# Kernel tuning notes

Hardware: AMD Instinct MI355X
Metric: run time of the kernel (lower is better)

## Reference

```python
import math
import jax
import jax.numpy as jnp
from jax import lax

D_MODEL = 1024
BATCH = 8
SEQ = 2048
DEPTH = 4

GRID_W = 64
CTX_LEN = 256
N_MIXERS = 4
N_CYCLES = DEPTH // N_MIXERS
Q_BLOCK = 128
ROPE_THETA = 10000.0
NORM_EPS = 1e-6
NEG_INF = -1e30

A_HEADS = 8
A_HEAD_DIM = 64
B_HEADS = 16
B_KV_HEADS = 4
B_HEAD_DIM = 64
B_WINDOW = 128
C_HEADS = 8
C_Q_RANK = 384
C_KV_RANK = 256
C_NOPE_DIM = 128
C_ROPE_DIM = 64
C_V_DIM = 128
D_HEADS = 8
D_KV_HEADS = 4
D_HEAD_DIM = 128
D_FF = 2816
CONV_W = 3


def rms_norm(x, g):
    xf = x.astype(jnp.float32)
    y = xf * lax.rsqrt(jnp.mean(xf * xf, axis=-1, keepdims=True) + NORM_EPS)
    return (y * g.astype(jnp.float32)).astype(x.dtype)


def modulate(x, g, shift, scale):
    return rms_norm(x, g) * (1.0 + scale) + shift


def axial_rope_tables(n_tokens, rot_dim):
    n_rows = n_tokens // GRID_W
    rows = jnp.repeat(jnp.arange(n_rows, dtype=jnp.float32), GRID_W)
    cols = jnp.tile(jnp.arange(GRID_W, dtype=jnp.float32), n_rows)
    n_freq = rot_dim // 4
    inv_freq = ROPE_THETA ** (-jnp.arange(n_freq, dtype=jnp.float32) / n_freq)
    ang = jnp.concatenate([rows[:, None] * inv_freq, cols[:, None] * inv_freq], axis=-1)
    return jnp.cos(ang), jnp.sin(ang)


def apply_rope(x, cos, sin):
    x1, x2 = jnp.split(x, 2, axis=-1)
    c = cos[:, None, :].astype(x.dtype)
    s = sin[:, None, :].astype(x.dtype)
    return jnp.concatenate([x1 * c - x2 * s, x1 * s + x2 * c], axis=-1)


def sweep_query_blocks(fn, q):
    b, s = q.shape[:2]
    nb = s // Q_BLOCK
    qb = jnp.moveaxis(q.reshape(b, nb, Q_BLOCK, *q.shape[2:]), 1, 0)
    out = lax.map(lambda a: fn(a[0], a[1]), (jnp.arange(nb), qb))
    return jnp.moveaxis(out, 0, 1).reshape(b, s, *out.shape[3:])


def gqa_attend(q, k, v, scale, mask=None, sink=None):
    b, nq, h, dh = q.shape
    hkv = k.shape[2]
    g = h // hkv
    qg = q.reshape(b, nq, hkv, g, dh)
    s = jnp.einsum('bqhgd,bkhd->bhgqk', qg, k).astype(jnp.float32) * scale
    if mask is not None:
        s = jnp.where(mask, s, NEG_INF)
    if sink is None:
        p = jax.nn.softmax(s, axis=-1)
    else:
        sink_col = jnp.broadcast_to(sink.astype(jnp.float32).reshape(1, hkv, g, 1, 1), s.shape[:-1] + (1,))
        p = jax.nn.softmax(jnp.concatenate([s, sink_col], axis=-1), axis=-1)[..., :-1]
    o = jnp.einsum('bhgqk,bkhd->bqhgd', p.astype(v.dtype), v)
    return o.reshape(b, nq, h, v.shape[-1])


def merge_heads(o, w_o):
    return o.reshape(o.shape[0], o.shape[1], -1) @ w_o


def mixer_diff(h_ctx, h_lat, layer_idx, need_ctx, w_qkv, w_o, lq1, lk1, lq2, lk2, subln_g):
    lambda_init = 0.8 - 0.6 * math.exp(-0.3 * layer_idx)
    f32 = jnp.float32
    lam = (jnp.exp(jnp.sum(lq1.astype(f32) * lk1.astype(f32)))
           - jnp.exp(jnp.sum(lq2.astype(f32) * lk2.astype(f32))) + lambda_init)
    scale = A_HEAD_DIM ** -0.5

    def project(h):
        b, s, _ = h.shape
        q, k, v = jnp.split(h @ w_qkv, 3, axis=-1)
        return (q.reshape(b, s, 2 * A_HEADS, A_HEAD_DIM),
                k.reshape(b, s, 2 * A_HEADS, A_HEAD_DIM),
                v.reshape(b, s, A_HEADS, 2 * A_HEAD_DIM))

    def attend(q, k, v):
        s = jnp.einsum('bqhd,bkhd->bhqk', q, k).astype(jnp.float32) * scale
        p = jax.nn.softmax(s, axis=-1)
        p = p.reshape(p.shape[0], A_HEADS, 2, p.shape[2], p.shape[3])
        diff = p[:, :, 0] - lam * p[:, :, 1]
        o = jnp.einsum('bhqk,bkhd->bqhd', diff.astype(v.dtype), v)
        return rms_norm(o, subln_g) * (1.0 - lambda_init)

    qc, kc, vc = project(h_ctx)
    ql, kl, vl = project(h_lat)
    cos, sin = axial_rope_tables(h_lat.shape[1], A_HEAD_DIM)
    ql, kl = apply_rope(ql, cos, sin), apply_rope(kl, cos, sin)
    k_all = jnp.concatenate([kc, kl], axis=1)
    v_all = jnp.concatenate([vc, vl], axis=1)
    ol = sweep_query_blocks(lambda i, qb: attend(qb, k_all, v_all), ql)
    oc = merge_heads(attend(qc, kc, vc), w_o) if need_ctx else None
    return oc, merge_heads(ol, w_o)


def mixer_window(h_ctx, h_lat, need_ctx, w_qkv, w_o, sink):
    nq, nkv = B_HEADS * B_HEAD_DIM, B_KV_HEADS * B_HEAD_DIM
    scale = B_HEAD_DIM ** -0.5

    def project(h):
        b, s, _ = h.shape
        q, k, v = jnp.split(h @ w_qkv, [nq, nq + nkv], axis=-1)
        return (q.reshape(b, s, B_HEADS, B_HEAD_DIM),
                k.reshape(b, s, B_KV_HEADS, B_HEAD_DIM),
                v.reshape(b, s, B_KV_HEADS, B_HEAD_DIM))

    qc, kc, vc = project(h_ctx)
    ql, kl, vl = project(h_lat)
    n_lat = h_lat.shape[1]
    cos, sin = axial_rope_tables(n_lat, B_HEAD_DIM)
    ql, kl = apply_rope(ql, cos, sin), apply_rope(kl, cos, sin)
    pad = ((0, 0), (B_WINDOW, B_WINDOW), (0, 0), (0, 0))
    kl_pad, vl_pad = jnp.pad(kl, pad), jnp.pad(vl, pad)
    span = Q_BLOCK + 2 * B_WINDOW
    ctx_mask = jnp.ones((Q_BLOCK, kc.shape[1]), dtype=bool)

    def block(i, qb):
        start = i * Q_BLOCK
        kw = lax.dynamic_slice_in_dim(kl_pad, start, span, axis=1)
        vw = lax.dynamic_slice_in_dim(vl_pad, start, span, axis=1)
        q_pos = start + jnp.arange(Q_BLOCK)
        k_pos = start - B_WINDOW + jnp.arange(span)
        band = (jnp.abs(q_pos[:, None] - k_pos[None, :]) <= B_WINDOW) & (k_pos >= 0) & (k_pos < n_lat)
        mask = jnp.concatenate([ctx_mask, band], axis=1)
        return gqa_attend(qb, jnp.concatenate([kc, kw], axis=1), jnp.concatenate([vc, vw], axis=1),
                          scale, mask=mask, sink=sink)

    ol = sweep_query_blocks(block, ql)
    oc = merge_heads(gqa_attend(qc, kc, vc, scale, sink=sink), w_o) if need_ctx else None
    return oc, merge_heads(ol, w_o)


def mixer_mla(h_ctx, h_lat, need_ctx, w_down, q_norm_g, kv_norm_g, w_uq, w_ukv, w_o):
    scale = (C_NOPE_DIM + C_ROPE_DIM) ** -0.5

    def project(h, rope):
        b, s, _ = h.shape
        cq, ckv, k_rope = jnp.split(h @ w_down, [C_Q_RANK, C_Q_RANK + C_KV_RANK], axis=-1)
        q = (rms_norm(cq, q_norm_g) @ w_uq).reshape(b, s, C_HEADS, C_NOPE_DIM + C_ROPE_DIM)
        kv = (rms_norm(ckv, kv_norm_g) @ w_ukv).reshape(b, s, C_HEADS, C_NOPE_DIM + C_V_DIM)
        q_nope, q_rope = jnp.split(q, [C_NOPE_DIM], axis=-1)
        k_nope, v = jnp.split(kv, [C_NOPE_DIM], axis=-1)
        k_rope = k_rope[:, :, None, :]
        if rope is not None:
            q_rope = apply_rope(q_rope, *rope)
            k_rope = apply_rope(k_rope, *rope)
        q = jnp.concatenate([q_nope, q_rope], axis=-1)
        k = jnp.concatenate([k_nope, jnp.broadcast_to(k_rope, (b, s, C_HEADS, C_ROPE_DIM))], axis=-1)
        return q, k, v

    qc, kc, vc = project(h_ctx, None)
    ql, kl, vl = project(h_lat, axial_rope_tables(h_lat.shape[1], C_ROPE_DIM))
    k_all = jnp.concatenate([kc, kl], axis=1)
    v_all = jnp.concatenate([vc, vl], axis=1)
    ol = sweep_query_blocks(lambda i, qb: gqa_attend(qb, k_all, v_all, scale), ql)
    oc = merge_heads(gqa_attend(qc, kc, vc, scale), w_o) if need_ctx else None
    return oc, merge_heads(ol, w_o)


def mixer_qknorm(h_ctx, h_lat, need_ctx, w_qkv, q_norm_g, k_norm_g, w_o):
    nq, nkv = D_HEADS * D_HEAD_DIM, D_KV_HEADS * D_HEAD_DIM
    scale = D_HEAD_DIM ** -0.5

    def project(h):
        b, s, _ = h.shape
        q, k, v = jnp.split(h @ w_qkv, [nq, nq + nkv], axis=-1)
        q = rms_norm(q.reshape(b, s, D_HEADS, D_HEAD_DIM), q_norm_g)
        k = rms_norm(k.reshape(b, s, D_KV_HEADS, D_HEAD_DIM), k_norm_g)
        return q, k, v.reshape(b, s, D_KV_HEADS, D_HEAD_DIM)

    qc, kc, vc = project(h_ctx)
    ql, kl, vl = project(h_lat)
    cos, sin = axial_rope_tables(h_lat.shape[1], D_HEAD_DIM)
    ql, kl = apply_rope(ql, cos, sin), apply_rope(kl, cos, sin)
    k_all = jnp.concatenate([kc, kl], axis=1)
    v_all = jnp.concatenate([vc, vl], axis=1)
    ol = sweep_query_blocks(lambda i, qb: gqa_attend(qb, k_all, v_all, scale), ql)
    oc = merge_heads(gqa_attend(qc, kc, vc, scale), w_o) if need_ctx else None
    return oc, merge_heads(ol, w_o)


def conv_ffn(h, w_up, conv_w, conv_b, w_down):
    s = h.shape[1]
    u = h @ w_up
    half = CONV_W // 2
    u_pad = jnp.pad(u, ((0, 0), (half, half), (0, 0)))
    y = conv_b
    for j in range(CONV_W):
        y = y + u_pad[:, j:j + s] * conv_w[j]
    a, g = jnp.split(y, 2, axis=-1)
    return (jax.nn.silu(a) * g) @ w_down


def setup_inputs(seed: int = 0) -> dict:
    key = jax.random.key(seed)
    ks = iter(jax.random.split(key, 40))

    def nrm(shape, scale):
        return jax.random.normal(next(ks), shape, jnp.float32) * scale

    def gain(shape):
        return 1.0 + nrm(shape, 0.02)

    D, L, R = D_MODEL, DEPTH, N_CYCLES
    a_width = 2 * A_HEADS * A_HEAD_DIM
    return {
        'x': nrm((BATCH, SEQ, D), 1.0),
        'c': nrm((BATCH, D), 1.0),
        'ctx': nrm((BATCH, CTX_LEN, D), 1.0),
        'c_ctx': nrm((D,), 1.0),
        'ada_w': nrm((L, D, 6 * D), 0.5 * D ** -0.5),
        'ada_b': nrm((L, 6 * D), 0.01),
        'norm1_g': gain((L, D)),
        'norm2_g': gain((L, D)),
        'ffn_up': nrm((L, D, 2 * D_FF), D ** -0.5),
        'ffn_conv_w': nrm((L, CONV_W, 2 * D_FF), CONV_W ** -0.5),
        'ffn_conv_b': nrm((L, 2 * D_FF), 0.01),
        'ffn_down': nrm((L, D_FF, D), D_FF ** -0.5),
        'a_w_qkv': nrm((R, D, 3 * a_width), D ** -0.5),
        'a_w_o': nrm((R, a_width, D), a_width ** -0.5),
        'a_lambda_q1': nrm((R, A_HEAD_DIM), 0.1),
        'a_lambda_k1': nrm((R, A_HEAD_DIM), 0.1),
        'a_lambda_q2': nrm((R, A_HEAD_DIM), 0.1),
        'a_lambda_k2': nrm((R, A_HEAD_DIM), 0.1),
        'a_subln_g': gain((R, 2 * A_HEAD_DIM)),
        'b_w_qkv': nrm((R, D, (B_HEADS + 2 * B_KV_HEADS) * B_HEAD_DIM), D ** -0.5),
        'b_w_o': nrm((R, B_HEADS * B_HEAD_DIM, D), (B_HEADS * B_HEAD_DIM) ** -0.5),
        'b_sink': nrm((R, B_HEADS), 0.5),
        'c_w_down': nrm((R, D, C_Q_RANK + C_KV_RANK + C_ROPE_DIM), D ** -0.5),
        'c_q_norm_g': gain((R, C_Q_RANK)),
        'c_kv_norm_g': gain((R, C_KV_RANK)),
        'c_w_uq': nrm((R, C_Q_RANK, C_HEADS * (C_NOPE_DIM + C_ROPE_DIM)), C_Q_RANK ** -0.5),
        'c_w_ukv': nrm((R, C_KV_RANK, C_HEADS * (C_NOPE_DIM + C_V_DIM)), C_KV_RANK ** -0.5),
        'c_w_o': nrm((R, C_HEADS * C_V_DIM, D), (C_HEADS * C_V_DIM) ** -0.5),
        'd_w_qkv': nrm((R, D, (D_HEADS + 2 * D_KV_HEADS) * D_HEAD_DIM), D ** -0.5),
        'd_q_norm_g': gain((R, D_HEAD_DIM)),
# ... rest of the reference not shown
```

## Files before the change

kernel.hip:

```cpp
#include <hip/hip_runtime.h>
#include <hip/hip_cooperative_groups.h>
#include <cstdio>
#include <cstring>
namespace cg = cooperative_groups;

#ifndef REF_ATTN
#define REF_ATTN 0
#endif
#ifndef MULTI_LAUNCH
#define MULTI_LAUNCH 0
#endif

typedef unsigned short u16;
using bf16x8 = __attribute__((ext_vector_type(8))) short;
using f32x16 = __attribute__((ext_vector_type(16))) float;
using u32x4 = __attribute__((ext_vector_type(4))) unsigned;
using u32x2 = __attribute__((ext_vector_type(2))) unsigned;
using f32x4 = __attribute__((ext_vector_type(4))) float;
using f32x2 = __attribute__((ext_vector_type(2))) float;
#define DI __device__ __forceinline__
DI int threadIdx_x_raw() { return (int)__builtin_amdgcn_workitem_id_x(); }

constexpr int DM = 1024, NBATCH = 8, SEQ = 2048, CTXL = 256, TPB = 2304, T = 18432, DFF = 2816;
constexpr int NTHR = 512;
// ... 156 lines not shown
  }
  __syncthreads();
  if (ok_item) {
    for (int i = t; i < 576; i += 256) {
      int c = i & 63;
      float v = red[i] + red[576 + i] + red[1152 + i] + red[1728 + i] + p.ada_b[layer * 6144 + n0 + c];
      p.MOD[((size_t)layer * 9 + (i >> 6)) * 6144 + n0 + c] = v;
    }
  }
  __syncthreads();
}

DI void sincos_acc(float ang, float& c, float& s) {
  float k = rintf(ang * 0.15915494309189535f);
  float x = fmaf(-k, 6.28318548202514648f, ang);
  x = fmaf(-k, -1.7484555e-7f, x);
  c = __cosf(x); s = __sinf(x);
}

DI void rope_item(const Params& p, int item) {
  int e = item * NTHR + tidx();
  if (e < 65536) {
    int pos = e >> 5, i = e & 31;
    int f = i & 15; float posv = (i < 16) ? (float)(pos >> 6) : (float)(pos & 63);
    float inv = exp2f(-(float)f / 16.f * 13.287712379549449f);
    float c, s; sincos_acc(posv * inv, c, s);
    p.rope64[e] = c; p.rope64[65536 + e] = s;
  } else {
    e -= 65536;
    int pos = e >> 6, i = e & 63;
    int f = i & 31; float posv = (i < 32) ? (float)(pos >> 6) : (float)(pos & 63);
    float inv = exp2f(-(float)f / 32.f * 13.287712379549449f);
    float c, s; sincos_acc(posv * inv, c, s);
    p.rope128[e] = c; p.rope128[131072 + e] = s;
  }
}

DI void prologue(const Params& p, char* smem) {
  const int n_mod2 = 48, n_rope = 384;
  const int G = gridDim.x;
#pragma unroll 1
  for (int i = blockIdx.x; i < n_mod2; i += G) mod_item2(p, 2 * i + (tidx() >> 8), true, smem);
  const int nconv0 = p.ltile[1];
  const int nct2 = (nconv0 + 3) >> 2;
  int start = (blockIdx.x + G - (n_mod2 % G)) % G;
#pragma unroll 1
  for (int i = start; i < nct2; i += G) convert_tiles(p, 4 * i, nconv0, smem);
#pragma unroll 1
  for (int i = blockIdx.x; i < n_rope; i += G) rope_item(p, i);
}

DI void norm_phase(const Params& p, int layer, int which  , bool lat_only) {
  const int lane = tidx() & 63, wave = tidx() >> 6;
  const int nrows = lat_only ? NBATCH * SEQ : T;
  const float* g = (which ? p.norm2_g : p.norm1_g) + layer * DM;
#pragma unroll 1
  for (int it = blockIdx.x; it * 16 < nrows; it += gridDim.x) {
    f32x4 v[2][4];
    int tt[2];
#pragma unroll
    for (int u = 0; u < 2; ++u) {
      int ri = it * 16 + wave * 2 + u;
      tt[u] = lat_only ? lat_token(ri) : ri;
      const float* xr = (layer == 0 && which == 0) ? xrow(p, tt[u]) : (const float*)rrow(p, tt[u]);
#pragma unroll
      for (int q = 0; q < 2; ++q) {
        v[u][2 * q] = *(const f32x4*)(xr + q * 512 + lane * 8);
        v[u][2 * q + 1] = *(const f32x4*)(xr + q * 512 + lane * 8 + 4);
      }
    }
#pragma unroll
    for (int u = 0; u < 2; ++u) {
      const int t = tt[u];
      const float* md = p.MOD + ((size_t)layer * 9 + modrow(t)) * 6144 + which * 3072;
      float ss = 0;
#pragma unroll
      for (int q = 0; q < 4; ++q) ss += v[u][q][0] * v[u][q][0] + v[u][q][1] * v[u][q][1] + v[u][q][2] * v[u][q][2] + v[u][q][3] * v[u][q][3];
      ss = wave_sum(ss);
      const float rstd = rsqrtf(ss * (1.f / DM) + EPS);
#pragma unroll
      for (int q = 0; q < 2; ++q) {
        const int cidx = q * 512 + lane * 8;
        unsigned w[4];
#pragma unroll
        for (int e = 0; e < 2; ++e) {
          const f32x4 gg = *(const f32x4*)(g + cidx + 4 * e);
          const f32x4 sh = *(const f32x4*)(md + cidx + 4 * e);
          const f32x4 sc = *(const f32x4*)(md + 1024 + cidx + 4 * e);
          const f32x4 y = v[u][2 * q + e] * rstd * gg * (sc + 1.f) + sh;
          w[2 * e] = pack2(y[0], y[1]); w[2 * e + 1] = pack2(y[2], y[3]);
        }
        *(u32x4*)(p.H + (size_t)t * DM + cidx) = u32x4{w[0], w[1], w[2], w[3]};
      }
    }
  }
}

DI void final_phase(const Params& p) {
  const int lane = tidx() & 63, wave = tidx() >> 6;
#pragma unroll 1
  for (int it = blockIdx.x; it * 8 < NBATCH * SEQ; it += gridDim.x) {
    int ri = it * 8 + wave;
    float* xr = p.out + (size_t)ri * DM;
    float4 v[4]; float ss = 0;
#pragma unroll
    for (int q = 0; q < 4; ++q) {
      v[q] = *(const float4*)(xr + q * 256 + lane * 4);
      ss += v[q].x * v[q].x + v[q].y * v[q].y + v[q].z * v[q].z + v[q].w * v[q].w;
    }
    ss = wave_sum(ss);
    float rstd = rsqrtf(ss * (1.f / DM) + EPS);
#pragma unroll
    for (int q = 0; q < 4; ++q) {
      int cidx = q * 256 + lane * 4;
      float4 gg = *(const float4*)(p.final_g + cidx);
      float4 o = {v[q].x * rstd * gg.x, v[q].y * rstd * gg.y, v[q].z * rstd * gg.z, v[q].w * rstd * gg.w};
      *(float4*)(xr + cidx) = o;
    }
  }
}

DI int swz128(int row, int chunk) { return row * 128 + ((chunk ^ ((row >> 1) & 7)) << 4); }


DI void mma_ktile(f32x16 (&acc)[4][2], unsigned a0, unsigned a1, unsigned a2, unsigned a3, unsigned b0, unsigned b1, unsigned b2, unsigned b3) {
  u32x4 f0, f1, f2, f3, f4, f5, f6, f7, f8, f9;
  asm volatile(
      "ds_read_b128 %8, %18 offset:0\n\t"
      "ds_read_b128 %9, %18 offset:4096\n\t"
      "ds_read_b128 %10, %18 offset:8192\n\t"
      "ds_read_b128 %11, %18 offset:12288\n\t"
      "ds_read_b128 %16, %22 offset:0\n\t"
      "ds_read_b128 %17, %22 offset:4096\n\t"
      "ds_read_b128 %12, %19 offset:0\n\t"
      "ds_read_b128 %13, %19 offset:4096\n\t"
      "ds_read_b128 %14, %19 offset:8192\n\t"
      "ds_read_b128 %15, %19 offset:12288\n\t"
      "s_waitcnt lgkmcnt(4)\n\t"
      "v_mfma_f32_32x32x16_bf16 %0, %8, %16, %0\n\t"
      "v_mfma_f32_32x32x16_bf16 %2, %9, %16, %2\n\t"
      "v_mfma_f32_32x32x16_bf16 %4, %10, %16, %4\n\t"
      "v_mfma_f32_32x32x16_bf16 %6, %11, %16, %6\n\t"
      "ds_read_b128 %16, %23 offset:0\n\t"
      "v_mfma_f32_32x32x16_bf16 %1, %8, %17, %1\n\t"
      "v_mfma_f32_32x32x16_bf16 %3, %9, %17, %3\n\t"
      "v_mfma_f32_32x32x16_bf16 %5, %10, %17, %5\n\t"
      "v_mfma_f32_32x32x16_bf16 %7, %11, %17, %7\n\t"
      "ds_read_b128 %17, %23 offset:4096\n\t"
      "ds_read_b128 %8, %20 offset:0\n\t"
      "ds_read_b128 %9, %20 offset:4096\n\t"
      "ds_read_b128 %10, %20 offset:8192\n\t"
      "ds_read_b128 %11, %20 offset:12288\n\t"
      "s_waitcnt lgkmcnt(5)\n\t"
      "v_mfma_f32_32x32x16_bf16 %0, %12, %16, %0\n\t"
      "v_mfma_f32_32x32x16_bf16 %2, %13, %16, %2\n\t"
// ... 108 lines not shown
  if (nx.Ap != nullptr) {
    const int prow_ = tid & 255;
    const bool isb = tid >= 256;
    const char* pp = isb ? (const char*)(nx.Bp + (long)prow_ * ldb) : (const char*)(nx.Ap + (long)prow_ * lda);
    if (isb || (prow_ >= nx.vlo && prow_ < nx.vhi)) {
      asm volatile("global_load_dword %0, %1, off\n\tglobal_load_dword %0, %1, off offset:128" : "=&v"(pf0) : "v"(pp) : "memory");
    }
  }
  pre();
  if (BND) {
    float* bnd = (float*)(smem + BND_OFF);
#pragma unroll
    for (int j = 0; j < 2; ++j) {
      const int col = wn * 64 + j * 32 + (lane & 31);
      if (h == 0) bnd[(2 * wm) * 256 + col] = acc[0][j][0];
      else bnd[(2 * wm + 1) * 256 + col] = acc[3][j][15];
    }
  }
#pragma unroll
  for (int q = 0; q < 2; ++q) {
    if (wm == q) {
#pragma unroll
      for (int i = 0; i < 4; ++i)
#pragma unroll
        for (int j = 0; j < 2; ++j)
#pragma unroll
          for (int r = 0; r < 16; ++r) {
            int rl = i * 32 + (r & 3) + 8 * (r >> 2) + 4 * h;
            int col = wn * 64 + j * 32 + (lane & 31);
            sC[rl * CLD + col] = acc[i][j][r];
          }
    }
    __syncthreads();
    epi(sC, q);
    __syncthreads();
  }
  asm volatile("s_waitcnt vmcnt(0)" :: "v"(pf0) : "memory");
}

DI void epi_store(const float* sC, int q, u16* dst, long ldd, const float* rowscale  , f32x4 cs) {
  const int lane = tidx() & 63, wave = tidx() >> 6;
#pragma unroll
  for (int rr = 0; rr < 16; ++rr) {
    const int lr = wave * 16 + rr, R = q * 128 + lr;
    f32x4 v = *(const f32x4*)(sC + lr * CLD + lane * 4);
    const float rs = rowscale ? rowscale[R] : 1.f;
    v = v * rs * cs;
    *(u32x2*)(dst + R * ldd + lane * 4) = u32x2{pack2(v[0], v[1]), pack2(v[2], v[3])};
  }
}

DI void epi_rope64(const Params& p, const float* sC, int q, u16* dst, long ldd, int tok0, int ropemask, const float* rowscale) {
  const int lane = tidx() & 63, wave = tidx() >> 6;
  const int g = lane >> 4, j = lane & 15;
  const int c1 = g * 64 + 2 * j, c2 = c1 + 32;
  const int r0 = tok0 % TPB;
  const bool rot = (r0 >= CTXL) && ((ropemask >> g) & 1);
#pragma unroll
  for (int hb = 0; hb < 2; ++hb) {
    float2 cs[8], sn[8];
    if (rot) {
#pragma unroll
      for (int rr = 0; rr < 8; ++rr) {
        const int pos = r0 - CTXL + q * 128 + wave * 16 + hb * 8 + rr;
        cs[rr] = *(const float2*)(p.rope64 + pos * 32 + 2 * j);
        sn[rr] = *(const float2*)(p.rope64 + 65536 + pos * 32 + 2 * j);
      }
    }
#pragma unroll
    for (int rr = 0; rr < 8; ++rr) {
      const int lr = wave * 16 + hb * 8 + rr, R = q * 128 + lr;
      const float rs = rowscale ? rowscale[R] : 1.f;
      float2 x1 = *(const float2*)(sC + lr * CLD + c1), x2 = *(const float2*)(sC + lr * CLD + c2);
      x1.x *= rs; x1.y *= rs; x2.x *= rs; x2.y *= rs;
      if (rot) {
        float a0 = x1.x * cs[rr].x - x2.x * sn[rr].x, a1 = x1.y * cs[rr].y - x2.y * sn[rr].y;
        float b0 = x1.x * sn[rr].x + x2.x * cs[rr].x, b1 = x1.y * sn[rr].y + x2.y * cs[rr].y;
        x1.x = a0; x1.y = a1; x2.x = b0; x2.y = b1;
      }
      *(unsigned*)(dst + R * ldd + c1) = pack2(x1.x, x1.y);
      *(unsigned*)(dst + R * ldd + c2) = pack2(x2.x, x2.y);
    }
  }
}

DI void epi_qknorm128(const Params& p, const float* sC, int q, u16* dst, long ldd, int tok0, const float* gvec) {
  const int lane = tidx() & 63, wave = tidx() >> 6;
  const int hd = lane >> 5, j = lane & 31;
  const int c1 = hd * 128 + 2 * j, c2 = c1 + 64;
  const int r0 = tok0 % TPB;
  const bool lat = r0 >= CTXL;
  const float2 g1 = *(const float2*)(gvec + 2 * j), g2 = *(const float2*)(gvec + 64 + 2 * j);
#pragma unroll
  for (int hb = 0; hb < 2; ++hb) {
    float2 cs[8], sn[8];
    if (lat) {
#pragma unroll
      for (int rr = 0; rr < 8; ++rr) {
        const int pos = r0 - CTXL + q * 128 + wave * 16 + hb * 8 + rr;
        cs[rr] = *(const float2*)(p.rope128 + pos * 64 + 2 * j);
        sn[rr] = *(const float2*)(p.rope128 + 131072 + pos * 64 + 2 * j);
      }
    }
#pragma unroll
    for (int rr = 0; rr < 8; ++rr) {
      const int lr = wave * 16 + hb * 8 + rr, R = q * 128 + lr;
      float2 x1 = *(const float2*)(sC + lr * CLD + c1), x2 = *(const float2*)(sC + lr * CLD + c2);
      float ss = x1.x * x1.x + x1.y * x1.y + x2.x * x2.x + x2.y * x2.y;
      ss += __shfl_xor(ss, 1); ss += __shfl_xor(ss, 2); ss += __shfl_xor(ss, 4); ss += __shfl_xor(ss, 8); ss += __shfl_xor(ss, 16);
      const float rstd = rsqrtf(ss * (1.f / 128.f) + EPS);
      x1.x *= rstd * g1.x; x1.y *= rstd * g1.y; x2.x *= rstd * g2.x; x2.y *= rstd * g2.y;
      if (lat) {
        float a0 = x1.x * cs[rr].x - x2.x * sn[rr].x, a1 = x1.y * cs[rr].y - x2.y * sn[rr].y;
        float b0 = x1.x * sn[rr].x + x2.x * cs[rr].x, b1 = x1.y * sn[rr].y + x2.y * cs[rr].y;
        x1.x = a0; x1.y = a1; x2.x = b0; x2.y = b1;
      }
      *(unsigned*)(dst + R * ldd + c1) = pack2(x1.x, x1.y);
      *(unsigned*)(dst + R * ldd + c2) = pack2(x2.x, x2.y);
    }
  }
}

DI void resid_load(const float* Rsrc, int q, int col0, f32x4 (&rv)[16]) {
  const int lane = tidx() & 63, wave = tidx() >> 6;
  const float* R = Rsrc + col0 + lane * 4 + (size_t)(q * 128 + wave * 16) * DM;
#pragma unroll
  for (int rr = 0; rr < 16; ++rr) rv[rr] = *(const f32x4*)(R + (size_t)rr * DM);
}
DI void epi_resid(const Params& p, const float* Rsrc, const float* sC, int q, int tok0, int col0, f32x4 g, f32x4 (&rv)[16]) {
  const int lane = tidx() & 63, wave = tidx() >> 6;
  float* R = rrow(p, tok0) + col0 + lane * 4 + (size_t)(q * 128 + wave * 16) * DM;
#pragma unroll
  for (int rr = 0; rr < 16; ++rr) {
    const f32x4 c = *(const f32x4*)(sC + (wave * 16 + rr) * CLD + lane * 4);
    *(f32x4*)(R + (size_t)rr * DM) = rv[rr] + g * c;
  }
  if (q < 1) resid_load(Rsrc, q + 1, col0, rv);
}

struct ConvW { float2 wa0, wa1, wa2, ba, wg0, wg1, wg2, bg; };
DI void conv_load(const Params& p, int layer, int nt, ConvW& w) {
  const int lane = tidx() & 63;
  const int j0 = nt * 128;
  const float* cw = p.conv_w + (size_t)layer * 3 * 5632;
  const float* cb = p.conv_b + (size_t)layer * 5632;
  const int ca = j0 + 2 * lane, cg_ = DFF + j0 + 2 * lane;
  w.wa0 = *(const float2*)(cw + ca); w.wa1 = *(const float2*)(cw + 5632 + ca); w.wa2 = *(const float2*)(cw + 2 * 5632 + ca); w.ba = *(const float2*)(cb + ca);
  w.wg0 = *(const float2*)(cw + cg_); w.wg1 = *(const float2*)(cw + 5632 + cg_); w.wg2 = *(const float2*)(cw + 2 * 5632 + cg_); w.bg = *(const float2*)(cb + cg_);
}
DI void epi_convgate(const Params& p, const float* sC, const float* bnd, int q, int tokbase, int pos0, int L, int seam, int nt, const ConvW& w) {
  const int lane = tidx() & 63, wave = tidx() >> 6;
  const int j0 = nt * 128;
  const float2 wa0 = w.wa0, wa1 = w.wa1, wa2 = w.wa2, ba = w.ba, wg0 = w.wg0, wg1 = w.wg1, wg2 = w.wg2, bg = w.bg;
#pragma unroll 1
  for (int hb = 0; hb < 2; ++hb) {
    const int lr0 = wave * 16 + hb * 8;
    float2 va[10], vg[10];
#pragma unroll
    for (int k = 0; k < 10; ++k) {
      const int lrk = lr0 - 1 + k;
      const float* rowp = lrk < 0 ? bnd + (2 * q - 1) * 256 : (lrk > 127 ? bnd + (2 * q + 2) * 256 : sC + lrk * CLD);
      va[k] = *(const float2*)(rowp + 2 * lane); vg[k] = *(const float2*)(rowp + 128 + 2 * lane);
    }
#pragma unroll
    for (int k = 0; k < 8; ++k) {
      const int R = q * 128 + lr0 + k;
      const int pos = pos0 + R;
      if (R == 0 || R == 255 || pos >= L) continue;
      f32x2 pa = {va[k].x, va[k].y}, pg = {vg[k].x, vg[k].y}, na = {va[k + 2].x, va[k + 2].y}, ng = {vg[k + 2].x, vg[k + 2].y};
      const f32x2 ca2 = {va[k + 1].x, va[k + 1].y}, cg2 = {vg[k + 1].x, vg[k + 1].y};
      if (pos == seam) { pa = f32x2{0.f, 0.f}; pg = f32x2{0.f, 0.f}; }
      if (pos + 1 == seam) { na = f32x2{0.f, 0.f}; ng = f32x2{0.f, 0.f}; }
// ... 464 lines not shown
      "s_waitcnt lgkmcnt(5)\n\t"
      "v_mfma_f32_32x32x16_bf16 %0, %4, %9, %0\n\t"
      "s_waitcnt lgkmcnt(4)\n\t"
      "v_mfma_f32_32x32x16_bf16 %1, %5, %9, %1\n\t"
      "s_waitcnt lgkmcnt(3)\n\t"
      "v_mfma_f32_32x32x16_bf16 %0, %6, %10, %0\n\t"
      "s_waitcnt lgkmcnt(2)\n\t"
      "v_mfma_f32_32x32x16_bf16 %1, %7, %10, %1\n\t"
      "s_waitcnt lgkmcnt(1)\n\t"
      "v_mfma_f32_32x32x16_bf16 %0, %2, %11, %0\n\t"
      "s_waitcnt lgkmcnt(0)\n\t"
      "v_mfma_f32_32x32x16_bf16 %1, %3, %11, %1\n\t"
      "s_nop 15\n\t"
      "s_nop 3\n\t"
      : "+v"(o[0]), "+v"(o[1]), "=&v"(t0), "=&v"(t1), "=&v"(t2), "=&v"(t3), "=&v"(t4), "=&v"(t5)
      : "v"(pb[0][0]), "v"(pb[0][1]), "v"(pb[1][0]), "v"(pb[1][1]), "v"(a[0]), "v"(a[1]), "v"(a[2]), "v"(a[3])
      : "memory");
}
DI void pv_asm_41(f32x16 (&o)[4], const bf16x8 (&pb)[1][2], const unsigned (&a)[2]) {
  u32x4 t0, t1, t2, t3, t4, t5;
  asm volatile(
      "ds_read_b128 %4, %12 offset:0\n\t"
      "ds_read_b128 %5, %12 offset:4096\n\t"
      "ds_read_b128 %6, %12 offset:8192\n\t"
      "ds_read_b128 %7, %12 offset:12288\n\t"
      "ds_read_b128 %8, %13 offset:0\n\t"
      "ds_read_b128 %9, %13 offset:4096\n\t"
      "s_waitcnt lgkmcnt(5)\n\t"
      "v_mfma_f32_32x32x16_bf16 %0, %4, %10, %0\n\t"
      "ds_read_b128 %4, %13 offset:8192\n\t"
      "s_waitcnt lgkmcnt(5)\n\t"
      "v_mfma_f32_32x32x16_bf16 %1, %5, %10, %1\n\t"
      "ds_read_b128 %5, %13 offset:12288\n\t"
      "s_waitcnt lgkmcnt(5)\n\t"
      "v_mfma_f32_32x32x16_bf16 %2, %6, %10, %2\n\t"
      "s_waitcnt lgkmcnt(4)\n\t"
      "v_mfma_f32_32x32x16_bf16 %3, %7, %10, %3\n\t"
      "s_waitcnt lgkmcnt(3)\n\t"
      "v_mfma_f32_32x32x16_bf16 %0, %8, %11, %0\n\t"
      "s_waitcnt lgkmcnt(2)\n\t"
      "v_mfma_f32_32x32x16_bf16 %1, %9, %11, %1\n\t"
      "s_waitcnt lgkmcnt(1)\n\t"
      "v_mfma_f32_32x32x16_bf16 %2, %4, %11, %2\n\t"
      "s_waitcnt lgkmcnt(0)\n\t"
      "v_mfma_f32_32x32x16_bf16 %3, %5, %11, %3\n\t"
      "s_nop 15\n\t"
      "s_nop 3\n\t"
      : "+v"(o[0]), "+v"(o[1]), "+v"(o[2]), "+v"(o[3]), "=&v"(t0), "=&v"(t1), "=&v"(t2), "=&v"(t3), "=&v"(t4), "=&v"(t5)
      : "v"(pb[0][0]), "v"(pb[0][1]), "v"(a[0]), "v"(a[1])
      : "memory");
}

template <int KIND>
DI void attn_item(const Params& p, int b, int hh, int qt, char* smem, float lam) {
  constexpr int DQK = KIND == 2 ? 192 : KIND == 3 ? 128 : 64;
  constexpr int DV = KIND == 1 ? 64 : 128;
  constexpr int KRB = KIND == 0 ? 256 : KIND == 1 ? 128 : KIND == 2 ? 384 : 256;
  constexpr int NQ = KIND == 0 ? 128 : 256;
  constexpr int NMB = KIND == 2 ? 1 : 2;
  constexpr int KCH = KRB / 16, NKC = 64 * KCH / 512, NVC = DV * 8 / 512, NC = DV / 32;
  constexpr int LDQ = KIND == 0 ? 2048 : KIND == 1 ? 1280 : 1536;
  constexpr int LDK = KIND == 0 ? 2048 : KIND == 1 ? 1280 : KIND == 2 ? 1024 : 1536;
  const int tid = tidx(), lane = tid & 63, wave = tid >> 6, h = lane >> 5, ql = lane & 31;
  const int grp = KIND == 0 ? (wave >> 2) : 0;
  const int wq = KIND == 0 ? (wave & 3) : wave;
  const int tokb = b * TPB;
  const int q0 = qt * NQ;
  const bool isctx = q0 < CTXL;
  int lo = 0, hi = 0;
  if (!isctx) {
    if (KIND == 1) {
      int s = q0 - CTXL;
      int a = s - 128; if (a < 0) a = 0;
      int e = s + 383; if (e > SEQ - 1) e = SEQ - 1;
      lo = (CTXL + a) >> 6; hi = ((CTXL + e) >> 6) + 1;
    } else { lo = 4; hi = 36; }
  }
  const int ntiles = 4 + (hi - lo);
  const float sl2 = (KIND == 2 ? 0.07216878364870322f : KIND == 3 ? 0.08838834764831845f : 0.125f) * 1.4426950408889634f;

  const u16* Ksrc; const u16* Vth; int qoff, aoff;
  if (KIND == 0) { qoff = (2 * hh + grp) * 64; Ksrc = p.QK + 1024 + hh * 128; Vth = p.Vt + (size_t)(hh * 128) * T; aoff = hh * 128; }
  else if (KIND == 1) { qoff = hh * 64; Ksrc = p.QK + 1024 + (hh >> 2) * 64; Vth = p.Vt + (size_t)((hh >> 2) * 64) * T; aoff = hh * 64; }
  else if (KIND == 2) { qoff = hh * 192; Ksrc = p.QK + (size_t)T * 1536 + hh * 128; Vth = p.Vt + (size_t)(hh * 128) * T; aoff = hh * 128; }
  else { qoff = hh * 128; Ksrc = p.QK + 1024 + (hh >> 1) * 128; Vth = p.Vt + (size_t)((hh >> 1) * 128) * T; aoff = hh * 128; }
  const int qtok = tokb + q0 + wq * 32 + ql;

  bf16x8 qf[DQK / 16];
  {
    const u16* qrow = p.QK + (size_t)qtok * LDQ + qoff;
#pragma unroll
    for (int ks = 0; ks < DQK / 16; ++ks) qf[ks] = *(const bf16x8*)(qrow + 16 * ks + 8 * h);
  }
  u32x4 rk[NKC], rv[NVC];
  auto gload = [&](int kt) {
    const int key0 = tokb + kt * 64;
#pragma unroll
    for (int i = 0; i < NKC; ++i) {
      int id = tid + 512 * i; int row = id / KCH, ch = id - row * KCH;
      const u16* src = (KIND == 2 && ch >= 16) ? p.KR + (size_t)(key0 + row) * 64 + (ch - 16) * 8
                                               : Ksrc + (size_t)(key0 + row) * LDK + ch * 8;
      rk[i] = *(const u32x4*)src;
    }
#pragma unroll
    for (int i = 0; i < NVC; ++i) {
      int id = tid + 512 * i; int row = id >> 3, ch = id & 7;
      rv[i] = *(const u32x4*)(Vth + (size_t)row * T + key0 + ch * 8);
// ... 64 lines not shown
      if (domask) {
#pragma unroll
        for (int mb = 0; mb < NMB; ++mb)
#pragma unroll
          for (int r = 0; r < 16; ++r) {
            int kpos = kt * 64 + 32 * (hb + mb) + 16 * (r >> 3) + 8 * h + (r & 7) - CTXL;
            int d = qpos - kpos; if (d < 0) d = -d;
            if (d > 128) sacc[mb][r] = -1e30f;
          }
      }
#pragma unroll
      for (int mb = 0; mb < NMB; ++mb)
#pragma unroll
        for (int r = 0; r < 16; r += 2) mx = fmaxf(mx, fmaxf(sacc[mb][r], sacc[mb][r + 1]));
      mx = xmax32(mx);
      const float mn = fmaxf(m, mx);
      const float nms = -mn * sl2;
      const float alpha = __builtin_amdgcn_exp2f((m - mn) * sl2);
      float sum = 0.f;
#pragma unroll
      for (int mb = 0; mb < NMB; ++mb)
#pragma unroll
        for (int r = 0; r < 16; ++r) { float pv = __builtin_amdgcn_exp2f(fmaf(sacc[mb][r], sl2, nms)); sacc[mb][r] = pv; sum += pv; }
      sum = xsum32(sum);
      l = l * alpha + sum; m = mn;
      if (__any(alpha != 1.f)) {
#pragma unroll
        for (int c = 0; c < NC; ++c)
#pragma unroll
          for (int r = 0; r < 16; ++r) oacc[c][r] *= alpha;
      }
      bf16x8 pb[NMB][2];
#pragma unroll
      for (int mb = 0; mb < NMB; ++mb)
#pragma unroll
        for (int s = 0; s < 2; ++s)
          pb[mb][s] = pack8(sacc[mb][8 * s], sacc[mb][8 * s + 1], sacc[mb][8 * s + 2], sacc[mb][8 * s + 3],
                            sacc[mb][8 * s + 4], sacc[mb][8 * s + 5], sacc[mb][8 * s + 6], sacc[mb][8 * s + 7]);
      {
        const unsigned vbase = lds0 + (unsigned)((ti & 1) * 40960 + 24576) + (unsigned)(ql * 128);
        unsigned va[NMB * 2];
#pragma unroll
        for (int mb = 0; mb < NMB; ++mb)
#pragma unroll
          for (int s = 0; s < 2; ++s) va[mb * 2 + s] = vbase + ((unsigned)((4 * (hb + mb) + 2 * s + h) ^ ((ql >> 1) & 7)) << 4);
        if (KIND == 1) pv_asm_22(*(f32x16(*)[2])&oacc, *(const bf16x8(*)[2][2])&pb, *(const unsigned(*)[4])&va);
        else if (KIND == 2) pv_asm_41(*(f32x16(*)[4])&oacc, *(const bf16x8(*)[1][2])&pb, *(const unsigned(*)[2])&va);
        else pv_asm_42(*(f32x16(*)[4])&oacc, *(const bf16x8(*)[2][2])&pb, *(const unsigned(*)[4])&va);
      }
    }
    if (ti + 1 < ntiles) sstore((ti + 1) & 1);
    __syncthreads();
  }
  float den = l;
  if (KIND == 1) den += __builtin_amdgcn_exp2f(p.b_sink[hh] * 1.4426950408889634f - m * sl2);
  const float inv = 1.f / den;
  constexpr int ORS = DV * 2 + 16;
  char* sO = smem + (KIND == 0 ? 65536 : 40960) + (KIND == 0 ? wq : wave) * (32 * ORS);
  if (KIND != 0) {
#pragma unroll
    for (int c = 0; c < NC; ++c)
#pragma unroll
      for (int r4 = 0; r4 < 4; ++r4) {
        int d = 32 * c + 8 * r4 + 4 * h;
        *(u32x2*)(sO + ql * ORS + d * 2) = u32x2{pack2(oacc[c][4 * r4] * inv, oacc[c][4 * r4 + 1] * inv),
                                                 pack2(oacc[c][4 * r4 + 2] * inv, oacc[c][4 * r4 + 3] * inv)};
      }
  } else {
    float* sX = (float*)smem;
    if (grp == 1) {
#pragma unroll
      for (int c = 0; c < NC; ++c)
#pragma unroll
        for (int r = 0; r < 16; ++r) sX[((wq * 4 + c) * 16 + r) * 64 + lane] = oacc[c][r] * inv;
    }
    __syncthreads();
    if (grp == 0) {
      float ss = 0.f;
#pragma unroll
      for (int c = 0; c < NC; ++c)
#pragma unroll
        for (int r = 0; r < 16; ++r) {
          float dv = oacc[c][r] * inv - lam * sX[((wq * 4 + c) * 16 + r) * 64 + lane];
          oacc[c][r] = dv; ss += dv * dv;
        }
      ss += __shfl_xor(ss, 32);
      const float rstd = rsqrtf(ss * (1.f / 128.f) + EPS) * 0.8f;
#pragma unroll
      for (int c = 0; c < NC; ++c)
#pragma unroll
        for (int r4 = 0; r4 < 4; ++r4) {
          int d = 32 * c + 8 * r4 + 4 * h;
          float4 g = *(const float4*)(p.a_subln + d);
          *(u32x2*)(sO + ql * ORS + d * 2) = u32x2{pack2(oacc[c][4 * r4] * rstd * g.x, oacc[c][4 * r4 + 1] * rstd * g.y),
                                                   pack2(oacc[c][4 * r4 + 2] * rstd * g.z, oacc[c][4 * r4 + 3] * rstd * g.w)};
        }
    }
  }
  if (KIND != 0 || grp == 0) {
    __threadfence_block();
    u16* obase = p.AO + (size_t)(tokb + q0 + wq * 32) * DM + aoff;
    constexpr int CPR = DV / 8;
#pragma unroll
    for (int k = 0; k < 32 * CPR / 64; ++k) {
      const int idx = k * 64 + lane;
      const int row = idx / CPR, ch = idx - row * CPR;
      const u32x4 v = *(const u32x4*)(sO + row * ORS + ch * 16);
      *(u32x4*)(obase + (size_t)row * DM + ch * 8) = v;
    }
  }
  if (KIND == 0) __syncthreads();
}

template <int KIND>
DI void attn_phase_mfma(const Params& p, bool lat_only, char* smem) {
  constexpr int NH = KIND == 1 ? 16 : 8;
  constexpr int QTC = KIND == 0 ? 2 : 1, QTL = KIND == 0 ? 16 : 8;
  float lam = 0.f;
  if (KIND == 0) {
    const int lane = tidx() & 63;
    float s1 = wave_sum(p.a_lq1[lane] * p.a_lk1[lane]);
    float s2 = wave_sum(p.a_lq2[lane] * p.a_lk2[lane]);
    lam = __expf(s1) - __expf(s2) + 0.2f;
  }
  const int n_lat = NBATCH * NH * QTL, n_ctx = lat_only ? 0 : NBATCH * NH * QTC;
#pragma unroll 1
  for (int i = blockIdx.x; i < n_lat + n_ctx; i += gridDim.x) {
    int b, hh, qt;
    if (i < n_lat) { b = i & 7; int j = i >> 3; hh = j / QTL; qt = QTC + (j - hh * QTL); }
    else { int i2 = i - n_lat; b = i2 & 7; int j = i2 >> 3; hh = j / QTC; qt = j - hh * QTC; }
    attn_item<KIND>(p, b, hh, qt, smem, lam);
  }
}


#define XB_TMO      128
#define XB_XCNT(j)  (256  + 64 * (j))
#define XB_XSUB(j)  (1280 + 64 * (j))
#define XB_XGEN(j)  (2304 + 64 * (j))
#define XB_TOP      3328
#define XB_TOPGEN   3392
#define XCD_BAR_WORDS 3456
#define XB_SPIN_CAP (1u << 18)
#define LAS __attribute__((address_space(3)))
DI unsigned xb_ld(unsigned* p)              { return __hip_atomic_load(p, __ATOMIC_RELAXED, __HIP_MEMORY_SCOPE_AGENT); }
DI unsigned xb_add(unsigned* p, unsigned v) { return __hip_atomic_fetch_add(p, v, __ATOMIC_RELAXED, __HIP_MEMORY_SCOPE_AGENT); }
DI unsigned xb_xcc_id() { return (unsigned)__builtin_amdgcn_s_getreg((3 << 11) | 20) & 0xFu; }
#define XB_SPIN(cond, bar) do { unsigned _sp = 0; while (cond) { __builtin_amdgcn_s_sleep(1); \
    if ((++_sp & 255u) == 0u) { if (xb_ld(&(bar)[XB_TMO])) break; if (_sp > XB_SPIN_CAP) { atomicAdd(&(bar)[XB_TMO], 1u); break; } } } } while (0)
struct XcdBarrier { unsigned* bar; unsigned x; volatile LAS unsigned* st; };
DI XcdBarrier xcd_barrier_post(unsigned* bar, volatile LAS unsigned* st) {
    XcdBarrier b; b.bar = bar; b.x = xb_xcc_id(); b.st = st;
    if (threadIdx.x == 0) (void)xb_add(&bar[XB_XCNT(b.x)], 1u);
    return b;
}
DI void xcd_barrier_complete(unsigned* bar, unsigned x, unsigned& nloc, unsigned& nx) {
    const unsigned G = gridDim.x * gridDim.y * gridDim.z;
    unsigned sum, cnt, mine, sp = 0u;
    for (;;) {
        sum = 0u; cnt = 0u; mine = 0u;
#pragma unroll
        for (unsigned j = 0; j < 16; ++j) { const unsigned c = xb_ld(&bar[XB_XCNT(j)]); sum += c; cnt += (c > 0u) ? 1u : 0u; mine = (j == x) ? c : mine; }
        if (sum == G) break;
        __builtin_amdgcn_s_sleep(1);
        if ((++sp & 255u) == 0u) { if (xb_ld(&bar[XB_TMO])) break; if (sp > XB_SPIN_CAP) { atomicAdd(&bar[XB_TMO], 1u); break; } }
    }
    nloc = mine > 0u ? mine : 1u; nx = cnt > 0u ? cnt : 1u;
}
DI void xcd_barrier(const XcdBarrier& b) {
    asm volatile("s_waitcnt vmcnt(0)" ::: "memory");
    __syncthreads();
    if (threadIdx.x == 0) {
        unsigned* bar = b.bar;
        __builtin_amdgcn_s_waitcnt(0);
        unsigned nloc = b.st[0], nx = b.st[1];
        if (nloc == 0u) { xcd_barrier_complete(bar, b.x, nloc, nx); b.st[0] = nloc; b.st[1] = nx; }
        const unsigned old = xb_add(&bar[XB_XSUB(b.x)], 1u);
        const unsigned gen = old / nloc;
        if (old + 1u == (gen + 1u) * nloc) {
            __builtin_amdgcn_fence(__ATOMIC_RELEASE, "agent");
            asm volatile("s_waitcnt vmcnt(0)" ::: "memory");
            const unsigned og = xb_add(&bar[XB_TOP], 1u);
            const unsigned tg = og / nx;
            if (og + 1u == (tg + 1u) * nx) xb_add(&bar[XB_TOPGEN], 1u);
// ... 167 lines not shown
```

Baseline: 4.302 ms.

## Batch-affine norm scheduling, vectorized rope epilogues, prefetch next attention item K/V

Norm and final phases now assign rows per batch group (blockIdx & 7) so each block touches one batch's tokens, likely for XCD/L2 locality. The rope64 and qknorm128 epilogues switch from float2 to f32x4 accesses, with each wave covering two rows per step. Attention items issue a one-dword prefetch of the next item's first K/V rows before the output epilogue to warm the cache. The risks are a skipped-work bug if gridDim isn't a multiple of 8, and extra register pressure.

```diff
diff --git a/kernel.hip b/kernel.hip
--- a/kernel.hip
+++ b/kernel.hip
@@ -232,16 +232,18 @@
 
 DI void norm_phase(const Params& p, int layer, int which  , bool lat_only) {
   const int lane = tidx() & 63, wave = tidx() >> 6;
-  const int nrows = lat_only ? NBATCH * SEQ : T;
+  const int nrows = lat_only ? SEQ : TPB;
+  const int grp8 = blockIdx.x & 7, slot = blockIdx.x >> 3, per = gridDim.x >> 3;
+  const int tbase = grp8 * TPB + (lat_only ? CTXL : 0);
   const float* g = (which ? p.norm2_g : p.norm1_g) + layer * DM;
 #pragma unroll 1
-  for (int it = blockIdx.x; it * 16 < nrows; it += gridDim.x) {
+  for (int it = slot; it * 16 < nrows && slot < per; it += per) {
     f32x4 v[2][4];
     int tt[2];
 #pragma unroll
     for (int u = 0; u < 2; ++u) {
       int ri = it * 16 + wave * 2 + u;
-      tt[u] = lat_only ? lat_token(ri) : ri;
+      tt[u] = tbase + ri;
       const float* xr = (layer == 0 && which == 0) ? xrow(p, tt[u]) : (const float*)rrow(p, tt[u]);
 #pragma unroll
       for (int q = 0; q < 2; ++q) {
@@ -278,9 +280,10 @@
 
 DI void final_phase(const Params& p) {
   const int lane = tidx() & 63, wave = tidx() >> 6;
-#pragma unroll 1
-  for (int it = blockIdx.x; it * 8 < NBATCH * SEQ; it += gridDim.x) {
-    int ri = it * 8 + wave;
+  const int grp8 = blockIdx.x & 7, slot = blockIdx.x >> 3, per = gridDim.x >> 3;
+#pragma unroll 1
+  for (int it = slot; it * 8 < SEQ && slot < per; it += per) {
+    int ri = grp8 * SEQ + it * 8 + wave;
     float* xr = p.out + (size_t)ri * DM;
     float4 v[4]; float ss = 0;
 #pragma unroll
@@ -495,72 +498,63 @@
 
 DI void epi_rope64(const Params& p, const float* sC, int q, u16* dst, long ldd, int tok0, int ropemask, const float* rowscale) {
   const int lane = tidx() & 63, wave = tidx() >> 6;
-  const int g = lane >> 4, j = lane & 15;
-  const int c1 = g * 64 + 2 * j, c2 = c1 + 32;
+  const int rsel = lane >> 5, g = (lane >> 3) & 3, j = lane & 7;
+  const int c1 = g * 64 + 4 * j, c2 = c1 + 32;
   const int r0 = tok0 % TPB;
   const bool rot = (r0 >= CTXL) && ((ropemask >> g) & 1);
-#pragma unroll
-  for (int hb = 0; hb < 2; ++hb) {
-    float2 cs[8], sn[8];
+  f32x4 cs[8], sn[8];
+  if (rot) {
+#pragma unroll
+    for (int rr = 0; rr < 8; ++rr) {
+      const int pos = r0 - CTXL + q * 128 + wave * 16 + 2 * rr + rsel;
+      cs[rr] = *(const f32x4*)(p.rope64 + pos * 32 + 4 * j);
+      sn[rr] = *(const f32x4*)(p.rope64 + 65536 + pos * 32 + 4 * j);
+    }
+  }
+#pragma unroll
+  for (int rr = 0; rr < 8; ++rr) {
+    const int lr = wave * 16 + 2 * rr + rsel, R = q * 128 + lr;
+    const float rs = rowscale ? rowscale[R] : 1.f;
+    f32x4 x1 = *(const f32x4*)(sC + lr * CLD + c1) * rs, x2 = *(const f32x4*)(sC + lr * CLD + c2) * rs;
     if (rot) {
-#pragma unroll
-      for (int rr = 0; rr < 8; ++rr) {
-        const int pos = r0 - CTXL + q * 128 + wave * 16 + hb * 8 + rr;
-        cs[rr] = *(const float2*)(p.rope64 + pos * 32 + 2 * j);
-        sn[rr] = *(const float2*)(p.rope64 + 65536 + pos * 32 + 2 * j);
-      }
-    }
-#pragma unroll
-    for (int rr = 0; rr < 8; ++rr) {
-      const int lr = wave * 16 + hb * 8 + rr, R = q * 128 + lr;
-      const float rs = rowscale ? rowscale[R] : 1.f;
-      float2 x1 = *(const float2*)(sC + lr * CLD + c1), x2 = *(const float2*)(sC + lr * CLD + c2);
-      x1.x *= rs; x1.y *= rs; x2.x *= rs; x2.y *= rs;
-      if (rot) {
-        float a0 = x1.x * cs[rr].x - x2.x * sn[rr].x, a1 = x1.y * cs[rr].y - x2.y * sn[rr].y;
-        float b0 = x1.x * sn[rr].x + x2.x * cs[rr].x, b1 = x1.y * sn[rr].y + x2.y * cs[rr].y;
-        x1.x = a0; x1.y = a1; x2.x = b0; x2.y = b1;
-      }
-      *(unsigned*)(dst + R * ldd + c1) = pack2(x1.x, x1.y);
-      *(unsigned*)(dst + R * ldd + c2) = pack2(x2.x, x2.y);
-    }
+      const f32x4 a = x1 * cs[rr] - x2 * sn[rr], b = x1 * sn[rr] + x2 * cs[rr];
+      x1 = a; x2 = b;
+    }
+    *(u32x2*)(dst + R * ldd + c1) = u32x2{pack2(x1[0], x1[1]), pack2(x1[2], x1[3])};
+    *(u32x2*)(dst + R * ldd + c2) = u32x2{pack2(x2[0], x2[1]), pack2(x2[2], x2[3])};
   }
 }
 
 DI void epi_qknorm128(const Params& p, const float* sC, int q, u16* dst, long ldd, int tok0, const float* gvec) {
   const int lane = tidx() & 63, wave = tidx() >> 6;
-  const int hd = lane >> 5, j = lane & 31;
-  const int c1 = hd * 128 + 2 * j, c2 = c1 + 64;
+  const int rsel = lane >> 5, hd = (lane >> 4) & 1, j = lane & 15;
+  const int c1 = hd * 128 + 4 * j, c2 = c1 + 64;
   const int r0 = tok0 % TPB;
   const bool lat = r0 >= CTXL;
-  const float2 g1 = *(const float2*)(gvec + 2 * j), g2 = *(const float2*)(gvec + 64 + 2 * j);
-#pragma unroll
-  for (int hb = 0; hb < 2; ++hb) {
-    float2 cs[8], sn[8];
+  const f32x4 g1 = *(const f32x4*)(gvec + 4 * j), g2 = *(const f32x4*)(gvec + 64 + 4 * j);
+  f32x4 cs[8], sn[8];
+  if (lat) {
+#pragma unroll
+    for (int rr = 0; rr < 8; ++rr) {
+      const int pos = r0 - CTXL + q * 128 + wave * 16 + 2 * rr + rsel;
+      cs[rr] = *(const f32x4*)(p.rope128 + pos * 64 + 4 * j);
+      sn[rr] = *(const f32x4*)(p.rope128 + 131072 + pos * 64 + 4 * j);
+    }
+  }
+#pragma unroll
+  for (int rr = 0; rr < 8; ++rr) {
+    const int lr = wave * 16 + 2 * rr + rsel, R = q * 128 + lr;
+    f32x4 x1 = *(const f32x4*)(sC + lr * CLD + c1), x2 = *(const f32x4*)(sC + lr * CLD + c2);
+    float ss = x1[0] * x1[0] + x1[1] * x1[1] + x1[2] * x1[2] + x1[3] * x1[3] + x2[0] * x2[0] + x2[1] * x2[1] + x2[2] * x2[2] + x2[3] * x2[3];
+    ss += __shfl_xor(ss, 1); ss += __shfl_xor(ss, 2); ss += __shfl_xor(ss, 4); ss += __shfl_xor(ss, 8);
+    const float rstd = rsqrtf(ss * (1.f / 128.f) + EPS);
+    x1 = x1 * rstd * g1; x2 = x2 * rstd * g2;
     if (lat) {
-#pragma unroll
-      for (int rr = 0; rr < 8; ++rr) {
-        const int pos = r0 - CTXL + q * 128 + wave * 16 + hb * 8 + rr;
-        cs[rr] = *(const float2*)(p.rope128 + pos * 64 + 2 * j);
-        sn[rr] = *(const float2*)(p.rope128 + 131072 + pos * 64 + 2 * j);
-      }
-    }
-#pragma unroll
-    for (int rr = 0; rr < 8; ++rr) {
-      const int lr = wave * 16 + hb * 8 + rr, R = q * 128 + lr;
-      float2 x1 = *(const float2*)(sC + lr * CLD + c1), x2 = *(const float2*)(sC + lr * CLD + c2);
-      float ss = x1.x * x1.x + x1.y * x1.y + x2.x * x2.x + x2.y * x2.y;
-      ss += __shfl_xor(ss, 1); ss += __shfl_xor(ss, 2); ss += __shfl_xor(ss, 4); ss += __shfl_xor(ss, 8); ss += __shfl_xor(ss, 16);
-      const float rstd = rsqrtf(ss * (1.f / 128.f) + EPS);
-      x1.x *= rstd * g1.x; x1.y *= rstd * g1.y; x2.x *= rstd * g2.x; x2.y *= rstd * g2.y;
-      if (lat) {
-        float a0 = x1.x * cs[rr].x - x2.x * sn[rr].x, a1 = x1.y * cs[rr].y - x2.y * sn[rr].y;
-        float b0 = x1.x * sn[rr].x + x2.x * cs[rr].x, b1 = x1.y * sn[rr].y + x2.y * cs[rr].y;
-        x1.x = a0; x1.y = a1; x2.x = b0; x2.y = b1;
-      }
-      *(unsigned*)(dst + R * ldd + c1) = pack2(x1.x, x1.y);
-      *(unsigned*)(dst + R * ldd + c2) = pack2(x2.x, x2.y);
-    }
+      const f32x4 a = x1 * cs[rr] - x2 * sn[rr], b = x1 * sn[rr] + x2 * cs[rr];
+      x1 = a; x2 = b;
+    }
+    *(u32x2*)(dst + R * ldd + c1) = u32x2{pack2(x1[0], x1[1]), pack2(x1[2], x1[3])};
+    *(u32x2*)(dst + R * ldd + c2) = u32x2{pack2(x2[0], x2[1]), pack2(x2[2], x2[3])};
   }
 }
 
@@ -1131,7 +1125,7 @@
 }
 
 template <int KIND>
-DI void attn_item(const Params& p, int b, int hh, int qt, char* smem, float lam) {
+DI void attn_item(const Params& p, int b, int hh, int qt, char* smem, float lam, int nb, int nhh) {
   constexpr int DQK = KIND == 2 ? 192 : KIND == 3 ? 128 : 64;
   constexpr int DV = KIND == 1 ? 64 : 128;
   constexpr int KRB = KIND == 0 ? 256 : KIND == 1 ? 128 : KIND == 2 ? 384 : 256;
@@ -1302,6 +1296,25 @@
     if (ti + 1 < ntiles) sstore((ti + 1) & 1);
     __syncthreads();
   }
+  unsigned pfa = 0u;
+  if (nb >= 0) {
+    const u16* K2; const u16* V2;
+    if (KIND == 0) { K2 = p.QK + 1024 + nhh * 128; V2 = p.Vt + (size_t)(nhh * 128) * T; }
+    else if (KIND == 1) { K2 = p.QK + 1024 + (nhh >> 2) * 64; V2 = p.Vt + (size_t)((nhh >> 2) * 64) * T; }
+    else if (KIND == 2) { K2 = p.QK + (size_t)T * 1536 + nhh * 128; V2 = p.Vt + (size_t)(nhh * 128) * T; }
+    else { K2 = p.QK + 1024 + (nhh >> 1) * 128; V2 = p.Vt + (size_t)((nhh >> 1) * 128) * T; }
+    constexpr int LK = KRB / 128;
+    const int tokb2 = nb * TPB;
+    const char* pp = nullptr;
+    if (tid < 64 * LK) {
+      const int row = tid / LK, ln = tid - row * LK;
+      if (KIND == 2 && ln == 2) pp = (const char*)(p.KR + (size_t)(tokb2 + row) * 64);
+      else pp = (const char*)(K2 + (size_t)(tokb2 + row) * LDK + ln * 64);
+    } else if (tid - 64 * LK < DV) {
+      pp = (const char*)(V2 + (size_t)(tid - 64 * LK) * T + tokb2);
+    }
+    if (pp) asm volatile("global_load_dword %0, %1, off" : "=v"(pfa) : "v"(pp) : "memory");
+  }
   float den = l;
   if (KIND == 1) den += __builtin_amdgcn_exp2f(p.b_sink[hh] * 1.4426950408889634f - m * sl2);
   const float inv = 1.f / den;
@@ -1359,6 +1372,7 @@
       *(u32x4*)(obase + (size_t)row * DM + ch * 8) = v;
     }
   }
+  asm volatile("s_waitcnt vmcnt(0)" :: "v"(pfa) : "memory");
   if (KIND == 0) __syncthreads();
 }
 
@@ -1379,7 +1393,15 @@
     int b, hh, qt;
     if (i < n_lat) { b = i & 7; int j = i >> 3; hh = j / QTL; qt = QTC + (j - hh * QTL); }
     else { int i2 = i - n_lat; b = i2 & 7; int j = i2 >> 3; hh = j / QTC; qt = j - hh * QTC; }
-    attn_item<KIND>(p, b, hh, qt, smem, lam);
+    int nb = -1, nhh = 0;
+    {
+      const int i3 = i + gridDim.x;
+      if (i3 < n_lat + n_ctx) {
+        if (i3 < n_lat) { nb = i3 & 7; nhh = (i3 >> 3) / QTL; }
+        else { const int i4 = i3 - n_lat; nb = i4 & 7; nhh = (i4 >> 3) / QTC; }
+      }
+    }
+    attn_item<KIND>(p, b, hh, qt, smem, lam, nb, nhh);
   }
 }
 
```

Result: no change. 4.262 ms (-0.9%).
